# Kernel tuning notes

Hardware: AMD Instinct MI355X
Metric: run time of the kernel (lower is better)

Reference implementation:

```python
"""Hybrid chunk-causal streaming encoder trunk, DEPTH layers, final RMSNorm.

Input  x: (BATCH, SEQ, D_MODEL) float32.  Output: (BATCH, SEQ, D_MODEL).
Even layers: parallel head groups of multi-head latent attention (MLA, low-rank
q / kv compression + decoupled rotary key, block-causal chunk mask) and
stick-breaking attention (no softmax, no positions, strictly causal), sharing one
combined input projection and one output projection (outputs concatenated).
Odd layers: chunked band attention (own chunk + 8 previous chunks) with a learned
per-head bias indexed by clipped relative distance.
Every layer: pre-RMSNorm -> mixer -> residual add, pre-RMSNorm -> SwiGLU -> residual add.
"""
import functools
import jax, jax.numpy as jnp
from jax import lax

D_MODEL = 1024
BATCH = 8
SEQ = 2048
DEPTH = 2

CHUNK = 64
Q_BLOCK = 128
MLA_HEADS = 8
MLA_NOPE = 64
MLA_ROPE = 32
MLA_V = 64
Q_LORA = 384
KV_LORA = 256
ROPE_THETA = 10000.0
SB_HEADS = 8
SB_DIM = 64
C_HEADS = 16
C_DIM = 64
LEFT_CHUNKS = 8
BAND = (LEFT_CHUNKS + 1) * CHUNK
REL_CLIP = 256
D_FF = -(-8 * D_MODEL // (3 * 256)) * 256
EVEN_IN = Q_LORA + KV_LORA + MLA_ROPE + 3 * SB_HEADS * SB_DIM
MIX_EVEN = MLA_HEADS * MLA_V + SB_HEADS * SB_DIM
MIX_ODD = C_HEADS * C_DIM
N_EVEN = (DEPTH + 1) // 2
N_ODD = DEPTH // 2
RMS_EPS = 1e-6


def rms_norm(x, g):
    x32 = x.astype(jnp.float32)
    y = x32 * lax.rsqrt(jnp.mean(x32 * x32, axis=-1, keepdims=True) + RMS_EPS)
    return (y * g.astype(jnp.float32)).astype(x.dtype)


def rope_tables(seq, dim):
    pos = jnp.arange(seq, dtype=jnp.float32)
    inv_freq = ROPE_THETA ** (-jnp.arange(0, dim, 2, dtype=jnp.float32) / dim)
    ang = pos[:, None] * inv_freq[None, :]
    return jnp.cos(ang), jnp.sin(ang)


def apply_rope(x, cos, sin):
    half = x.shape[-1] // 2
    c, s = cos.astype(x.dtype), sin.astype(x.dtype)
    x1, x2 = x[..., :half], x[..., half:]
    return jnp.concatenate([x1 * c - x2 * s, x2 * c + x1 * s], axis=-1)


def swiglu(u, w_gate, w_up, w_down):
    return (jax.nn.silu(u @ w_gate) * (u @ w_up)) @ w_down


def mla_stick_breaking_mixer(u, w_in, g_cq, w_uq, g_ckv, w_ukv, w_out):
    """Parallel head groups: MLA (8 heads) | stick-breaking (8 heads). u: (B,S,D)."""
    bsz, seq, _ = u.shape
    proj = u @ w_in
    o1 = Q_LORA
    o2 = o1 + KV_LORA
    o3 = o2 + MLA_ROPE
    nb = SB_HEADS * SB_DIM
    c_q, c_kv, k_r = proj[..., :o1], proj[..., o1:o2], proj[..., o2:o3]
    q_b = proj[..., o3:o3 + nb].reshape(bsz, seq, SB_HEADS, SB_DIM)
    k_b = proj[..., o3 + nb:o3 + 2 * nb].reshape(bsz, seq, SB_HEADS, SB_DIM)
    v_b = proj[..., o3 + 2 * nb:].reshape(bsz, seq, SB_HEADS, SB_DIM)

    cos, sin = rope_tables(seq, MLA_ROPE)
    q_a = (rms_norm(c_q, g_cq) @ w_uq).reshape(bsz, seq, MLA_HEADS, MLA_NOPE + MLA_ROPE)
    q_a = jnp.concatenate([q_a[..., :MLA_NOPE],
                           apply_rope(q_a[..., MLA_NOPE:], cos[:, None, :], sin[:, None, :])], axis=-1)
    kv = (rms_norm(c_kv, g_ckv) @ w_ukv).reshape(bsz, seq, MLA_HEADS, MLA_NOPE + MLA_V)
    k_rope = apply_rope(k_r, cos, sin)
    k_a = jnp.concatenate([kv[..., :MLA_NOPE],
                           jnp.broadcast_to(k_rope[:, :, None, :], (bsz, seq, MLA_HEADS, MLA_ROPE))], axis=-1)
    v_a = kv[..., MLA_NOPE:]
    scale_a = (MLA_NOPE + MLA_ROPE) ** -0.5
    scale_b = SB_DIM ** -0.5

    outs_a, outs_b = [], []
    for blk in range(seq // Q_BLOCK):
        t0 = blk * Q_BLOCK
        kend = t0 + Q_BLOCK
        t_pos = t0 + jnp.arange(Q_BLOCK)[:, None]
        s_pos = jnp.arange(kend)[None, :]
        s_a = jnp.einsum('bqhd,bkhd->bhqk', q_a[:, t0:kend], k_a[:, :kend]).astype(jnp.float32) * scale_a
        chunk_ok = (s_pos // CHUNK) <= (t_pos // CHUNK)
        p_a = jax.nn.softmax(jnp.where(chunk_ok, s_a, -jnp.inf), axis=-1)
        outs_a.append(jnp.einsum('bhqk,bkhd->bqhd', p_a.astype(v_a.dtype), v_a[:, :kend]))
        z = jnp.einsum('bqhd,bkhd->bhqk', q_b[:, t0:kend], k_b[:, :kend]).astype(jnp.float32) * scale_b
        before = s_pos < t_pos
        log_keep = jnp.where(before, jax.nn.log_sigmoid(-z), 0.0)
        log_between = lax.cumsum(log_keep, axis=3, reverse=True) - log_keep
        w_b = jnp.where(before, jnp.exp(jax.nn.log_sigmoid(z) + log_between), 0.0)
        outs_b.append(jnp.einsum('bhqk,bkhd->bqhd', w_b.astype(v_b.dtype), v_b[:, :kend]))

    o_a = jnp.concatenate(outs_a, axis=1).reshape(bsz, seq, MLA_HEADS * MLA_V)
    o_b = jnp.concatenate(outs_b, axis=1).reshape(bsz, seq, SB_HEADS * SB_DIM)
    return jnp.concatenate([o_a, o_b], axis=-1) @ w_out


def chunk_band_mixer(u, w_qkv, rel_bias, w_out):
    """Each chunk attends to itself and the previous LEFT_CHUNKS chunks. u: (B,S,D)."""
    bsz, seq, _ = u.shape
    n_chunks = seq // CHUNK
    qkv = (u @ w_qkv).reshape(bsz, n_chunks, CHUNK, 3, C_HEADS, C_DIM)
    q, k, v = qkv[:, :, :, 0], qkv[:, :, :, 1], qkv[:, :, :, 2]
    pad = ((0, 0), (LEFT_CHUNKS, 0), (0, 0), (0, 0), (0, 0))
    k_p = jnp.pad(k, pad)
    v_p = jnp.pad(v, pad)
    scores = jnp.concatenate(
        [jnp.einsum('bnqhd,bnkhd->bnhqk', q, k_p[:, i:i + n_chunks]) for i in range(LEFT_CHUNKS + 1)],
        axis=-1).astype(jnp.float32) * (C_DIM ** -0.5)
    q_in = jnp.arange(CHUNK)[:, None]
    j = jnp.arange(BAND)[None, :]
    rel = (LEFT_CHUNKS - j // CHUNK) * CHUNK + q_in - j % CHUNK
    bias = rel_bias[:, jnp.clip(rel, -REL_CLIP, REL_CLIP) + REL_CLIP]
    valid = (jnp.arange(n_chunks)[:, None] - LEFT_CHUNKS + j // CHUNK) >= 0
    scores = scores + bias.astype(jnp.float32)[None, None]
    p = jax.nn.softmax(jnp.where(valid[None, :, None, None, :], scores, -jnp.inf), axis=-1).astype(v.dtype)
    parts = [jnp.einsum('bnhqk,bnkhd->bnqhd', p[..., i * CHUNK:(i + 1) * CHUNK], v_p[:, i:i + n_chunks])
             for i in range(LEFT_CHUNKS + 1)]
    o = functools.reduce(jnp.add, parts)
    return o.reshape(bsz, seq, MIX_ODD) @ w_out


def setup_inputs(seed: int = 0) -> dict:
    key = jax.random.key(seed)
    ks = jax.random.split(key, 17)
    f32 = jnp.float32

    def nrm(k, shape, fan_in):
        return jax.random.normal(k, shape, f32) * (fan_in ** -0.5)

    def gain(k, shape):
        return 1.0 + 0.05 * jax.random.normal(k, shape, f32)

    return {
        "x": jax.random.normal(ks[0], (BATCH, SEQ, D_MODEL), f32),
        "ev_w_in": nrm(ks[1], (N_EVEN, D_MODEL, EVEN_IN), D_MODEL),
        "ev_g_cq": gain(ks[2], (N_EVEN, Q_LORA)),
        "ev_w_uq": nrm(ks[3], (N_EVEN, Q_LORA, MLA_HEADS * (MLA_NOPE + MLA_ROPE)), Q_LORA),
        "ev_g_ckv": gain(ks[4], (N_EVEN, KV_LORA)),
        "ev_w_ukv": nrm(ks[5], (N_EVEN, KV_LORA, MLA_HEADS * (MLA_NOPE + MLA_V)), KV_LORA),
        "ev_w_out": nrm(ks[6], (N_EVEN, MIX_EVEN, D_MODEL), MIX_EVEN),
        "od_w_qkv": nrm(ks[7], (N_ODD, D_MODEL, 3 * MIX_ODD), D_MODEL),
        "od_rel_bias": 0.1 * jax.random.normal(ks[8], (N_ODD, C_HEADS, 2 * REL_CLIP + 1), f32),
        "od_w_out": nrm(ks[9], (N_ODD, MIX_ODD, D_MODEL), MIX_ODD),
        "g_mix": gain(ks[10], (DEPTH, D_MODEL)),
        "g_ffn": gain(ks[11], (DEPTH, D_MODEL)),
        "w_gate": nrm(ks[12], (DEPTH, D_MODEL, D_FF), D_MODEL),
        "w_up": nrm(ks[13], (DEPTH, D_MODEL, D_FF), D_MODEL),
        "w_down": nrm(ks[14], (DEPTH, D_FF, D_MODEL), D_FF),
        "g_final": gain(ks[15], (D_MODEL,)),
    }


def reference(x, ev_w_in, ev_g_cq, ev_w_uq, ev_g_ckv, ev_w_ukv, ev_w_out,
              od_w_qkv, od_rel_bias, od_w_out, g_mix, g_ffn, w_gate, w_up, w_down, g_final):
    h = x
    for layer in range(DEPTH):
        u = rms_norm(h, g_mix[layer])
        if layer % 2 == 0:
            i = layer // 2
            h = h + mla_stick_breaking_mixer(u, ev_w_in[i], ev_g_cq[i], ev_w_uq[i],
                                             ev_g_ckv[i], ev_w_ukv[i], ev_w_out[i])
        else:
            i = layer // 2
            h = h + chunk_band_mixer(u, od_w_qkv[i], od_rel_bias[i], od_w_out[i])
        u = rms_norm(h, g_ffn[layer])
        h = h + swiglu(u, w_gate[layer], w_up[layer], w_down[layer])
    return rms_norm(h, g_final)
```

## Files before the change

### kernel.hip

```cpp
#include <hip/hip_runtime.h>
#include <hip/hip_cooperative_groups.h>
#include <cstdio>
#include <cstdint>
namespace cg = cooperative_groups;
#define REP_MLA 1
#define REP_SB 1
#define REP_BAND 1
#define REP_GU 1

#define LAS __attribute__((address_space(3)))
typedef unsigned short bf16_t;
typedef short bf16x8 __attribute__((ext_vector_type(8)));
typedef float f32x4 __attribute__((ext_vector_type(4)));
typedef float f32x2 __attribute__((ext_vector_type(2)));
typedef unsigned u32x4 __attribute__((ext_vector_type(4)));
typedef unsigned u32x2 __attribute__((ext_vector_type(2)));

constexpr int MTOK = 16384, SEQ = 2048, DM = 1024, DFF = 2816;
constexpr int NPROJ = 2208, NPROJ_P = 2304;
constexpr int C_CKV = 384, C_KR = 640, C_QB = 672, C_KB = 1184, C_VB = 1696;
constexpr int NQA = 768, NKVA = 1024, NQKV = 3072;
constexpr float RMS_EPS = 1e-6f;
constexpr float LOG2E = 1.4426950408889634f;
constexpr float QSCALE_A = 0.10206207261596577f * LOG2E;
constexpr float QSCALE_C = 0.125f * LOG2E;

constexpr size_t KiB = 1024, MiB = 1u << 20;
constexpr size_t WS_SSQ = 216 * MiB;
constexpr size_t WS_ROPE = 512 * KiB;
constexpr size_t WS_CTL = 768 * KiB, CTL_BYTES = 32 * KiB; constexpr int CW_PANEL = 4096;
constexpr size_t WS_WIN = 1 * MiB;
constexpr size_t WS_WUQ = WS_WIN + (size_t)NPROJ_P * DM * 2;
constexpr size_t WS_WUKV = WS_WUQ + (size_t)NQA * 384 * 2;
constexpr size_t WS_WO0 = WS_WUKV + (size_t)NKVA * 256 * 2;
constexpr size_t WS_WGU0 = WS_WO0 + (size_t)DM * DM * 2;
constexpr size_t WS_WD0 = WS_WGU0 + (size_t)2 * DFF * DM * 2;
constexpr size_t WS_WQKV = WS_WD0 + (size_t)DM * DFF * 2;
constexpr size_t WS_WO1 = WS_WQKV + (size_t)NQKV * DM * 2;
constexpr size_t WS_WGU1 = WS_WO1 + (size_t)DM * DM * 2;
constexpr size_t WS_WD1 = WS_WGU1 + (size_t)2 * DFF * DM * 2;
constexpr size_t WS_WEND = WS_WD1 + (size_t)DM * DFF * 2;
constexpr size_t WS_HB = 50 * MiB;
constexpr size_t WS_A = 82 * MiB;
constexpr size_t WS_ATT = 178 * MiB;
constexpr size_t WS_SSQP = 210 * MiB;
constexpr size_t WS_END = 218 * MiB;
static_assert(WS_WEND <= WS_HB, "weights fit");
constexpr size_t OUT_QA = 0, OUT_KVA = 24 * MiB;

constexpr int NTHREADS = 512;
constexpr int LDS_BYTES = 147456;

__device__ __forceinline__ unsigned cvt_pk_bf16(float lo, float hi) { unsigned r; asm volatile("v_cvt_pk_bf16_f32 %0, %1, %2" : "=v"(r) : "v"(lo), "v"(hi)); return r; }
__device__ __forceinline__ float bflo(unsigned w) { return __uint_as_float(w << 16); }
__device__ __forceinline__ float bfhi(unsigned w) { return __uint_as_float(w & 0xffff0000u); }
__device__ __forceinline__ void unpack8(const u32x4 w, float* f) {
    f[0] = bflo(w.x); f[1] = bfhi(w.x); f[2] = bflo(w.y); f[3] = bfhi(w.y); f[4] = bflo(w.z); f[5] = bfhi(w.z); f[6] = bflo(w.w); f[7] = bfhi(w.w);
}
__device__ __forceinline__ float wave_sum(float v) {
#pragma unroll
    for (int o = 1; o < 64; o <<= 1) v += __shfl_xor(v, o);
    return v;
}
__device__ __forceinline__ float dot4(const f32x4 a) { return (a[0] * a[0] + a[1] * a[1]) + (a[2] * a[2] + a[3] * a[3]); }

struct Unit { int pm, pn; };
typedef unsigned long long u64;
__device__ __forceinline__ u64 ssq_fix(float s) { const unsigned hi = (unsigned)s; const unsigned lo = (unsigned)((s - (float)hi) * 4294967296.0f); return ((u64)hi << 32) | (u64)lo; }
__device__ __forceinline__ float ssq_val(const u64 v) { return (float)(unsigned)(v >> 32) + (float)(unsigned)v * 2.3283064365386963e-10f; }
__device__ __forceinline__ float ssq_get(const u64* p, int row) { return ssq_val(p[row]); }
__device__ __forceinline__ void ssq_add(u64* p, int row, float s) { atomicAdd(p + row, ssq_fix(s)); }


template <int MODE> struct EpiScale {
    static constexpr bool PERM = false, AFTER_DRAIN = false;
    bf16_t* O; int ldc; const u64* ssq_in; float inv_n; u64* ssq_a; u64* ssq_b; const f32x2* rope;
    __device__ __forceinline__ void operator()(const f32x4 (&acc)[2][2][4][2], const Unit& u, int wr, int wc, int fr, int fq) const {
        const int cb0 = u.pn * 256 + wc * 32;
        u64 sv[2][4];
#pragma unroll
        for (int ai = 0; ai < 2; ++ai)
#pragma unroll
            for (int m = 0; m < 4; ++m) sv[ai][m] = ssq_in[u.pm * 256 + ai * 128 + wr * 64 + m * 16 + fr];
#pragma unroll
        for (int ai = 0; ai < 2; ++ai)
#pragma unroll
            for (int m = 0; m < 4; ++m) {
                const int row = u.pm * 256 + ai * 128 + wr * 64 + m * 16 + fr;
                const float r = rsqrtf(ssq_val(sv[ai][m]) * inv_n + RMS_EPS);
                const int pos = row & (SEQ - 1);
#pragma unroll
                for (int bj = 0; bj < 2; ++bj) {
                    const int cb = cb0 + 128 * bj;
                    float sc = r;
                    if (MODE == 1) sc *= QSCALE_A;
                    if (MODE == 3) { if (cb < 1024) sc *= QSCALE_C; }
                    f32x4 v0 = acc[ai][bj][m][0] * sc, v1 = acc[ai][bj][m][1] * sc;
                    bool ropeg = false;
                    if (MODE == 0) ropeg = (cb == C_KR);
                    if (MODE == 1) ropeg = ((cb % 96) == 64);
                    if (ropeg) {
#pragma unroll
                        for (int j = 0; j < 4; ++j) { const f32x2 cs = rope[pos * 16 + 4 * fq + j]; const float x1 = v0[j], x2 = v1[j]; v0[j] = x1 * cs.x - x2 * cs.y; v1[j] = x2 * cs.x + x1 * cs.y; }
                    }
                    if (MODE == 0) {
                        if (cb < C_KR) { float s = dot4(v0) + dot4(v1); s += __shfl_xor(s, 16); s += __shfl_xor(s, 32); if (fq == 0) ssq_add(cb < C_CKV ? ssq_a : ssq_b, row, s); }
// ... 44 lines not shown
struct EpiSwiglu {
    static constexpr bool PERM = true, AFTER_DRAIN = false;
    bf16_t* O; const u64* ssq_in;
    __device__ __forceinline__ void operator()(const f32x4 (&acc)[2][2][4][2], const Unit& u, int wr, int wc, int fr, int fq) const {
        u64 sv[2][4];
#pragma unroll
        for (int ai = 0; ai < 2; ++ai)
#pragma unroll
            for (int m = 0; m < 4; ++m) sv[ai][m] = ssq_in[u.pm * 256 + ai * 128 + wr * 64 + m * 16 + fr];
#pragma unroll
        for (int ai = 0; ai < 2; ++ai)
#pragma unroll
            for (int m = 0; m < 4; ++m) {
                const int row = u.pm * 256 + ai * 128 + wr * 64 + m * 16 + fr;
                const float r = rsqrtf(ssq_val(sv[ai][m]) * (1.0f / DM) + RMS_EPS);
                float a[8];
#pragma unroll
                for (int n = 0; n < 2; ++n)
#pragma unroll
                    for (int j = 0; j < 4; ++j) { const float g = acc[ai][0][m][n][j] * r, uu = acc[ai][1][m][n][j] * r; a[4 * n + j] = g * __builtin_amdgcn_rcpf(1.0f + __expf(-g)) * uu; }
                u32x4 w; w.x = cvt_pk_bf16(a[0], a[1]); w.y = cvt_pk_bf16(a[2], a[3]); w.z = cvt_pk_bf16(a[4], a[5]); w.w = cvt_pk_bf16(a[6], a[7]);
                *(u32x4*)(O + (size_t)row * DFF + u.pn * 128 + wc * 32 + 8 * fq) = w;
            }
    }
};

struct EpiFinal {
    static constexpr bool PERM = false, AFTER_DRAIN = true;
    const bf16_t* hb; u64* ssq; unsigned* cnt; const float* gfin; float* out;
    __device__ __forceinline__ void operator()(const f32x4 (&)[2][2][4][2], const Unit&, int, int, int, int) const {}
    __device__ __forceinline__ void fused(f32x4 (&acc)[2][2][4][2], const Unit& u, int wr, int wc, int fr, int fq, LAS unsigned char*, int, int) const {
#pragma unroll
        for (int ai = 0; ai < 2; ++ai) {
            u32x2 b[4][2][2];
#pragma unroll
            for (int m = 0; m < 4; ++m)
#pragma unroll
                for (int bj = 0; bj < 2; ++bj)
#pragma unroll
                    for (int n = 0; n < 2; ++n) b[m][bj][n] = *(const u32x2*)(hb + (size_t)(u.pm * 256 + ai * 128 + wr * 64 + m * 16 + fr) * DM + u.pn * 256 + bj * 128 + wc * 32 + 16 * n + 4 * fq);
#pragma unroll
            for (int m = 0; m < 4; ++m) {
                const int row = u.pm * 256 + ai * 128 + wr * 64 + m * 16 + fr;
                float s = 0.f;
#pragma unroll
                for (int bj = 0; bj < 2; ++bj)
#pragma unroll
                    for (int n = 0; n < 2; ++n) {
                        const f32x4 a = acc[ai][bj][m][n]; const u32x2 bb = b[m][bj][n];
                        f32x4 h; h[0] = bflo(bb.x) + a[0]; h[1] = bfhi(bb.x) + a[1]; h[2] = bflo(bb.y) + a[2]; h[3] = bfhi(bb.y) + a[3];
                        acc[ai][bj][m][n] = h; s += dot4(h);
                    }
                s += __shfl_xor(s, 16); s += __shfl_xor(s, 32);
                if (fq == 0) ssq_add(ssq, row, s);
            }
            asm volatile("" ::: "memory");
        }
        asm volatile("s_waitcnt vmcnt(0)" ::: "memory");
        __syncthreads();
        if (threadIdx.x == 0) {
            unsigned* c = cnt + 16 * u.pm;
            __hip_atomic_fetch_add(c, 1u, __ATOMIC_RELEASE, __HIP_MEMORY_SCOPE_AGENT);
            unsigned sp = 0;
            while (__hip_atomic_load(c, __ATOMIC_RELAXED, __HIP_MEMORY_SCOPE_AGENT) < 4u) { __builtin_amdgcn_s_sleep(1); if (++sp > (1u << 22)) break; }
            __builtin_amdgcn_fence(__ATOMIC_ACQUIRE, "agent");
            asm volatile("s_waitcnt vmcnt(0)" ::: "memory");
        }
        __syncthreads();
        u64 sv[2][4];
#pragma unroll
        for (int ai = 0; ai < 2; ++ai)
#pragma unroll
            for (int m = 0; m < 4; ++m) sv[ai][m] = __hip_atomic_load(ssq + (u.pm * 256 + ai * 128 + wr * 64 + m * 16 + fr), __ATOMIC_RELAXED, __HIP_MEMORY_SCOPE_AGENT);
        f32x4 g4[2][2];
#pragma unroll
        for (int bj = 0; bj < 2; ++bj)
#pragma unroll
            for (int n = 0; n < 2; ++n) g4[bj][n] = *(const f32x4*)(gfin + u.pn * 256 + bj * 128 + wc * 32 + 16 * n + 4 * fq);
#pragma unroll
        for (int ai = 0; ai < 2; ++ai)
#pragma unroll
            for (int m = 0; m < 4; ++m) {
                const int row = u.pm * 256 + ai * 128 + wr * 64 + m * 16 + fr;
                const float r = rsqrtf(ssq_val(sv[ai][m]) * (1.0f / DM) + RMS_EPS);
#pragma unroll
                for (int bj = 0; bj < 2; ++bj)
#pragma unroll
                    for (int n = 0; n < 2; ++n) *(f32x4*)(out + (size_t)row * DM + u.pn * 256 + bj * 128 + wc * 32 + 16 * n + 4 * fq) = acc[ai][bj][m][n] * r * g4[bj][n];
            }
    }
};

__host__ __device__ __forceinline__ int perm32(int rho) { const int n = rho >> 4, i = rho & 15; return 8 * (i >> 2) + 4 * n + (i & 3); }
template <class Epi>
__device__ __forceinline__ void gemm_naive(const bf16_t* A, int lda, const bf16_t* Bt, int ldb, int nM, int nN, int K, const Epi& E) {
    constexpr bool PERM = Epi::PERM;
    const int tid = threadIdx.x, wid = tid >> 6, lane = tid & 63, wr = wid >> 2, wc = wid & 3, fr = lane & 15, fq = lane >> 4;
    for (int unit = blockIdx.x; unit < nM * nN; unit += gridDim.x) {
        Unit u; u.pm = unit / nN; u.pn = unit % nN;
        f32x4 acc[2][2][4][2];
#pragma unroll
        for (int a = 0; a < 2; ++a)
#pragma unroll
            for (int b = 0; b < 2; ++b)
#pragma unroll
                for (int m = 0; m < 4; ++m)
#pragma unroll
// ... 145 lines not shown
        if constexpr (ALIGN_EPI) { if (wr == 1) PG8_BAR; }
    }
    PG8_WAIT_V(0);
    if constexpr (!ALIGN_EPI) { if (wr == 0) PG8_BAR; }
    PG8_BAR;
    if constexpr (Epi::AFTER_DRAIN) { E.fused(acc, cur, wr, wc, fr, fq, lds, wid, lane); S.done(cur); }
#undef PG8_SA
#undef PG8_SB
#undef PG8_STAGE
#undef PG8_LDA
#undef PG8_LDB
#undef PG8_MMA
#undef PG8_WAIT_V
#undef PG8_WAIT_L
#undef PG8_BAR
#undef PG8_SCHED
}
template <class Epi>
__device__ __forceinline__ void gemm_fast(LAS unsigned char* lds, const bf16_t* A, int lda, const bf16_t* Bt, int ldb, int M, int N, int K, const Epi& E) {
    Gemm g{A, Bt, M, N, K, lda, ldb}; StaticOrder S; S.init(M, N, (int)gridDim.x, (int)blockIdx.x);
    gemm_phase<Epi, StaticOrder, !Epi::AFTER_DRAIN, true>(lds, g, S, E);
}

__device__ __forceinline__ void p0_item(const float* W, int K, int N, const float* g, bf16_t* WT, int ldt, int mode, LAS float* scr, int item, int lane) {
    const int nblk = N / 32, kb = item / nblk, nb = item % nblk, k0 = 64 * kb, n0 = 32 * nb;
    { const int kr = lane >> 3, ch = lane & 7; f32x4 v[8];
#pragma unroll
      for (int i = 0; i < 8; ++i) v[i] = *(const f32x4*)(W + (size_t)(k0 + 8 * i + kr) * N + n0 + 4 * ch);
#pragma unroll
      for (int i = 0; i < 8; ++i) { const int kk = 8 * i + kr; const float gs = g ? g[k0 + kk] : 1.0f; LAS float* d = scr + kk * 33 + 4 * ch; d[0] = v[i][0] * gs; d[1] = v[i][1] * gs; d[2] = v[i][2] * gs; d[3] = v[i][3] * gs; } }
    asm volatile("s_waitcnt lgkmcnt(0)" ::: "memory");
    const int c = lane & 7;
#pragma unroll
    for (int j = 0; j < 4; ++j) {
        const int n = (lane >> 3) + 8 * j; const LAS float* s = scr + (8 * c) * 33 + n;
        u32x4 o; o.x = cvt_pk_bf16(s[0 * 33], s[1 * 33]); o.y = cvt_pk_bf16(s[2 * 33], s[3 * 33]); o.z = cvt_pk_bf16(s[4 * 33], s[5 * 33]); o.w = cvt_pk_bf16(s[6 * 33], s[7 * 33]);
        const int nn = n0 + n; const int row = (mode == 0) ? nn : ((nn >> 7) * 256 + (mode == 2 ? 128 : 0) + (nn & 127));
        *(u32x4*)(WT + (size_t)row * ldt + k0 + 8 * c) = o;
    }
    asm volatile("s_waitcnt lgkmcnt(0)" ::: "memory");
}


typedef float f32x16 __attribute__((ext_vector_type(16)));
constexpr int AT_VSTR = 72;
constexpr int AT_KBUF = 64 * 104 * 2, AT_VBUF = 64 * AT_VSTR * 2;
constexpr int AT_OFF_K = 0, AT_OFF_V = 2 * AT_KBUF, AT_OFF_BIAS = 2 * AT_KBUF + 2 * AT_VBUF, AT_OFF_FLAG = AT_OFF_BIAS + 2304;
__device__ __forceinline__ int crow16(int r, int hi) { return (r & 3) + 8 * (r >> 2) + 4 * hi; }
__device__ __forceinline__ int vperm(int key) { const int k16 = key & 15; return (key & ~15) + 8 * ((k16 >> 2) & 1) + 4 * (k16 >> 3) + (k16 & 3); }
__device__ __forceinline__ bf16x8 pack8(float a0, float a1, float a2, float a3, float a4, float a5, float a6, float a7) {
    u32x4 w; w.x = cvt_pk_bf16(a0, a1); w.y = cvt_pk_bf16(a2, a3); w.z = cvt_pk_bf16(a4, a5); w.w = cvt_pk_bf16(a6, a7); return __builtin_bit_cast(bf16x8, w);
}

__device__ __forceinline__ float max3f(float a, float b, float c) { float r; asm("v_max3_f32 %0, %1, %2, %3" : "=v"(r) : "v"(a), "v"(b), "v"(c)); return r; }
template <int MODE>
__device__ __forceinline__ void attn_unit(LAS unsigned char* lds, int q0, const bf16_t* Qp, int ldq, const bf16_t* Kp, int ldk, const bf16_t* Krp, int ldkr, const bf16_t* Vp, int ldv, bf16_t* Op, const float* bias_g) {
    constexpr int DQK = (MODE == 0) ? 96 : 64, NDD = DQK / 16, KSTR = DQK + 8;
    int tid_ = threadIdx.x; asm volatile("" : "+v"(tid_));
    const int tid = tid_, lane = tid & 63, wid = __builtin_amdgcn_readfirstlane(tid >> 6), l31 = lane & 31, hi = lane >> 5;
    const int t0w = q0 + 32 * wid, trow = t0w + l31, nq = t0w >> 6;
    LAS float* biasl = (LAS float*)(lds + AT_OFF_BIAS);
    LAS int* flags = (LAS int*)(lds + AT_OFF_FLAG);
    if (MODE == 2) { for (int i = tid; i < 513; i += NTHREADS) biasl[i] = bias_g[i] * LOG2E; }
    bf16x8 qf[NDD];
#pragma unroll
    for (int dd = 0; dd < NDD; ++dd) qf[dd] = *(const bf16x8*)(Qp + (size_t)trow * ldq + 16 * dd + 8 * hi);
    f32x16 o0, o1;
#pragma unroll
    for (int r = 0; r < 16; ++r) { o0[r] = 0.f; o1[r] = 0.f; }
    float mref = 0.f, lrow = 0.f, carry = 0.f; bool first = true;
    f32x16 negm;
#pragma unroll
    for (int r = 0; r < 16; ++r) negm[r] = 0.f;
    const int kt_hi = (q0 + 255) >> 6;
    int kt_lo = 0; if (MODE == 2) { kt_lo = (q0 >> 6) - 8; if (kt_lo < 0) kt_lo = 0; }
    const int nt = kt_hi - kt_lo + 1;
    const int skey = tid >> 3, sch = tid & 7, rkey = tid >> 2, rch = tid & 3;
    const int vcol = vperm(lane);
    u32x4 kreg, krreg, vreg;
#define AT_KT(i) ((MODE == 1) ? (kt_hi - (i)) : (kt_lo + (i)))
#define AT_LOAD(kt) do { const size_t kb_ = (size_t)(kt) * 64; \
        kreg = *(const u32x4*)(Kp + (kb_ + skey) * ldk + sch * 8); \
        if (MODE == 0) { if (tid < 256) krreg = *(const u32x4*)(Krp + (kb_ + rkey) * ldkr + rch * 8); } \
        vreg = *(const u32x4*)(Vp + (kb_ + lane) * ldv + wid * 8); } while (0)
#define AT_STORE(bufi) do { LAS bf16_t* Ks_ = (LAS bf16_t*)(lds + AT_OFF_K + (bufi) * AT_KBUF); LAS bf16_t* Vt_ = (LAS bf16_t*)(lds + AT_OFF_V + (bufi) * AT_VBUF); \
        *(LAS u32x4*)(Ks_ + skey * KSTR + sch * 8) = kreg; \
        if (MODE == 0) { if (tid < 256) *(LAS u32x4*)(Ks_ + rkey * KSTR + 64 + rch * 8) = krreg; } \
        LAS bf16_t* vd_ = Vt_ + (wid * 8) * AT_VSTR + vcol; \
        vd_[0 * AT_VSTR] = (bf16_t)(vreg.x & 0xffffu); vd_[1 * AT_VSTR] = (bf16_t)(vreg.x >> 16); vd_[2 * AT_VSTR] = (bf16_t)(vreg.y & 0xffffu); vd_[3 * AT_VSTR] = (bf16_t)(vreg.y >> 16); \
        vd_[4 * AT_VSTR] = (bf16_t)(vreg.z & 0xffffu); vd_[5 * AT_VSTR] = (bf16_t)(vreg.z >> 16); vd_[6 * AT_VSTR] = (bf16_t)(vreg.w & 0xffffu); vd_[7 * AT_VSTR] = (bf16_t)(vreg.w >> 16); } while (0)
    AT_LOAD(AT_KT(0)); AT_STORE(0);
    __syncthreads();
    for (int i = 0; i < nt; ++i) {
        const int kt = AT_KT(i);
        if (i + 1 < nt) AT_LOAD(AT_KT(i + 1));
        bool part;
        if (MODE == 0) part = (kt <= nq);
        else if (MODE == 1) part = (64 * kt <= t0w + 30);
        else part = (kt <= nq) && (kt >= nq - 8);
        if (part) {
            const LAS bf16_t* Ks = (const LAS bf16_t*)(lds + AT_OFF_K + (i & 1) * AT_KBUF); const LAS bf16_t* Vt = (const LAS bf16_t*)(lds + AT_OFF_V + (i & 1) * AT_VBUF);
            f32x16 p0, p1;
            if (MODE == 1) {
#pragma unroll
                for (int r = 0; r < 16; ++r) { p0[r] = 0.f; p1[r] = 0.f; }
            } else { p0 = negm; p1 = negm; }
#pragma unroll
            for (int dd = 0; dd < NDD; ++dd) {
                const bf16x8 a0 = *(const LAS bf16x8*)(Ks + l31 * KSTR + 16 * dd + 8 * hi), a1 = *(const LAS bf16x8*)(Ks + (32 + l31) * KSTR + 16 * dd + 8 * hi);
                p0 = __builtin_amdgcn_mfma_f32_32x32x16_bf16(a0, qf[dd], p0, 0, 0, 0); p1 = __builtin_amdgcn_mfma_f32_32x32x16_bf16(a1, qf[dd], p1, 0, 0, 0);
            }
            if (MODE != 1) {
                if (MODE == 2) {
                    if (nq - kt >= 5) { const float cb = biasl[512];
#pragma unroll
                        for (int r = 0; r < 16; ++r) { p0[r] += cb; p1[r] += cb; }
                    } else {
                        const int relb = trow - 64 * kt - 4 * hi;
#pragma unroll
                        for (int r = 0; r < 16; ++r) {
                            int rel0 = relb - ((r & 3) + 8 * (r >> 2)); int rel1 = rel0 - 32;
                            rel0 = rel0 > 256 ? 256 : rel0; rel1 = rel1 > 256 ? 256 : rel1;
                            p0[r] += biasl[256 + rel0]; p1[r] += biasl[256 + rel1];
                        }
                    }
                }
                float mx = max3f(p0[0], p1[0], p0[1]);
#pragma unroll
                for (int r = 1; r < 15; r += 2) { mx = max3f(mx, p1[r], p0[r + 1]); mx = max3f(mx, p1[r + 1], p0[(r + 2 > 15) ? 15 : (r + 2)]); }
                mx = fmaxf(mx, p1[15]);
                mx = fmaxf(mx, __shfl_xor(mx, 32));
                if (first || __any(mx > 8.0f)) {
                    const float dl = first ? mx : fmaxf(mx, 0.f);
                    mref += dl;
#pragma unroll
                    for (int r = 0; r < 16; ++r) { p0[r] -= dl; p1[r] -= dl; }
                    if (!first) { const float f = __builtin_amdgcn_exp2f(-dl); lrow *= f;
#pragma unroll
                        for (int r = 0; r < 16; ++r) { o0[r] *= f; o1[r] *= f; } }
#pragma unroll
                    for (int r = 0; r < 16; ++r) negm[r] = -mref;
                    first = false;
                }
                float rs = 0.f;
#pragma unroll
                for (int r = 0; r < 16; ++r) { p0[r] = __builtin_amdgcn_exp2f(p0[r]); p1[r] = __builtin_amdgcn_exp2f(p1[r]); rs += p0[r] + p1[r]; }
                lrow += rs;
            } else {
                const bool need_mask = (64 * kt + 63 >= t0w);
                const int kvb = 64 * kt + 4 * hi;
                float gs[8], lkq0[16], lkq1[16];
#pragma unroll
                for (int g = 0; g < 8; ++g) {
                    float s4 = 0.f;
#pragma unroll
                    for (int c = 0; c < 4; ++c) {
                        const int r = 4 * (g & 3) + c;
                        const float z2 = ((g < 4) ? p0[r] : p1[r]) * (0.125f * LOG2E);
                        const float sp2 = fmaxf(z2, 0.f) + __builtin_amdgcn_logf(1.0f + __builtin_amdgcn_exp2f(-fabsf(z2)));
                        const bool valid = !need_mask || (kvb + 8 * g + c < trow);
                        const float lk = valid ? -sp2 : 0.f;
                        const float ls = valid ? (z2 - sp2) : -1e30f;
                        if (g < 4) { p0[r] = ls; } else { p1[r] = ls; }
                        s4 += lk;
                        if (g < 4) { lkq0[r] = lk; } else { lkq1[r] = lk; }
                    }
                    gs[g] = s4;
                }
                float run = 0.f, after[8];
#pragma unroll
                for (int g = 7; g >= 0; --g) { const float pg = __shfl_xor(gs[g], 32); after[g] = run + (hi == 0 ? pg : 0.f); run += gs[g] + pg; }
#pragma unroll
                for (int g = 0; g < 8; ++g) {
                    float suf = carry + after[g];
#pragma unroll
                    for (int c = 3; c >= 0; --c) {
                        const int r = 4 * (g & 3) + c;
                        if (g < 4) { p0[r] = __builtin_amdgcn_exp2f(p0[r] + suf); suf += lkq0[r]; } else { p1[r] = __builtin_amdgcn_exp2f(p1[r] + suf); suf += lkq1[r]; }
                    }
                }
                carry += run;
            }
            const bf16x8 pb0 = pack8(p0[0], p0[1], p0[2], p0[3], p0[4], p0[5], p0[6], p0[7]), pb1 = pack8(p0[8], p0[9], p0[10], p0[11], p0[12], p0[13], p0[14], p0[15]);
            const bf16x8 pb2 = pack8(p1[0], p1[1], p1[2], p1[3], p1[4], p1[5], p1[6], p1[7]), pb3 = pack8(p1[8], p1[9], p1[10], p1[11], p1[12], p1[13], p1[14], p1[15]);
            const LAS bf16_t* v0p = Vt + l31 * AT_VSTR + 8 * hi; const LAS bf16_t* v1p = Vt + (32 + l31) * AT_VSTR + 8 * hi;
            o0 = __builtin_amdgcn_mfma_f32_32x32x16_bf16(*(const LAS bf16x8*)(v0p + 0), pb0, o0, 0, 0, 0);  o1 = __builtin_amdgcn_mfma_f32_32x32x16_bf16(*(const LAS bf16x8*)(v1p + 0), pb0, o1, 0, 0, 0);
            o0 = __builtin_amdgcn_mfma_f32_32x32x16_bf16(*(const LAS bf16x8*)(v0p + 16), pb1, o0, 0, 0, 0); o1 = __builtin_amdgcn_mfma_f32_32x32x16_bf16(*(const LAS bf16x8*)(v1p + 16), pb1, o1, 0, 0, 0);
            o0 = __builtin_amdgcn_mfma_f32_32x32x16_bf16(*(const LAS bf16x8*)(v0p + 32), pb2, o0, 0, 0, 0); o1 = __builtin_amdgcn_mfma_f32_32x32x16_bf16(*(const LAS bf16x8*)(v1p + 32), pb2, o1, 0, 0, 0);
            o0 = __builtin_amdgcn_mfma_f32_32x32x16_bf16(*(const LAS bf16x8*)(v0p + 48), pb3, o0, 0, 0, 0); o1 = __builtin_amdgcn_mfma_f32_32x32x16_bf16(*(const LAS bf16x8*)(v1p + 48), pb3, o1, 0, 0, 0);
        }
        if (i + 1 < nt) AT_STORE((i + 1) & 1);
        if (MODE == 1) { const int done = __all(carry < -151.0f) ? 1 : 0; if (lane == 0) flags[(i & 1) * 8 + wid] = done; }
        __syncthreads();
        if (MODE == 1) {
            int alld = 1;
#pragma unroll
            for (int w8 = 0; w8 < 8; ++w8) alld &= flags[(i & 1) * 8 + w8];
            if (alld) break;
        }
    }
    if (MODE == 1) __syncthreads();
    float inv = 1.0f;
    if (MODE != 1) { const float lt = lrow + __shfl_xor(lrow, 32); inv = 1.0f / lt; }
    bf16_t* orow = Op + (size_t)trow * DM + 4 * hi;
#pragma unroll
    for (int g = 0; g < 4; ++g) {
        u32x2 w0, w1;
        w0.x = cvt_pk_bf16(o0[4 * g] * inv, o0[4 * g + 1] * inv); w0.y = cvt_pk_bf16(o0[4 * g + 2] * inv, o0[4 * g + 3] * inv);
        w1.x = cvt_pk_bf16(o1[4 * g] * inv, o1[4 * g + 1] * inv); w1.y = cvt_pk_bf16(o1[4 * g + 2] * inv, o1[4 * g + 3] * inv);
        *(u32x2*)(orow + 8 * g) = w0; *(u32x2*)(orow + 32 + 8 * g) = w1;
    }
#undef AT_KT
#undef AT_LOAD
#undef AT_STORE
}


#define XB_TMO      128
#define XB_XCNT(j)  (256  + 64 * (j))
#define XB_XSUB(j)  (1280 + 64 * (j))
#define XB_XGEN(j)  (2304 + 64 * (j))
#define XB_TOP      3328
#define XB_TOPGEN   3392
#define XCD_BAR_WORDS 3456
#define XB_SPIN_CAP (1u << 18)
__device__ __forceinline__ unsigned xb_ld(unsigned* p)              { return __hip_atomic_load(p, __ATOMIC_RELAXED, __HIP_MEMORY_SCOPE_AGENT); }
__device__ __forceinline__ unsigned xb_add(unsigned* p, unsigned v) { return __hip_atomic_fetch_add(p, v, __ATOMIC_RELAXED, __HIP_MEMORY_SCOPE_AGENT); }
__device__ __forceinline__ unsigned xb_xcc_id() { return (unsigned)__builtin_amdgcn_s_getreg((3 << 11) | 20) & 0xFu; }
#define XB_SPIN(cond, bar) do { unsigned _sp = 0; while (cond) { __builtin_amdgcn_s_sleep(1); \
    if ((++_sp & 255u) == 0u) { if (xb_ld(&(bar)[XB_TMO])) break; if (_sp > XB_SPIN_CAP) { atomicAdd(&(bar)[XB_TMO], 1u); break; } } } } while (0)
struct XcdBarrier { unsigned* bar; unsigned x; volatile LAS unsigned* st; };
__device__ __forceinline__ XcdBarrier xcd_barrier_post(unsigned* bar, volatile LAS unsigned* st) {
    XcdBarrier b; b.bar = bar; b.x = xb_xcc_id(); b.st = st;
    if (threadIdx.x == 0) (void)xb_add(&bar[XB_XCNT(b.x)], 1u);
    return b;
}
__device__ __forceinline__ void xcd_barrier_complete(unsigned* bar, unsigned x, unsigned& nloc, unsigned& nx) {
    const unsigned G = gridDim.x * gridDim.y * gridDim.z;
    unsigned sum, cnt, mine, sp = 0u;
    for (;;) {
        sum = 0u; cnt = 0u; mine = 0u;
#pragma unroll
// ... 207 lines not shown
            const int pos = i >> 4, fi = i & 15;
            const float inv_freq = __builtin_amdgcn_exp2f(-(float)fi * (13.287712379549449f / 16.0f));
            const float ang = (float)pos * inv_freq;
            float tr = ang * 0.15915494309189535f; tr -= floorf(tr);
            rope[i] = (f32x2){__builtin_amdgcn_cosf(tr), __builtin_amdgcn_sinf(tr)};
        }
        for (int m = gw; m < MTOK; m += NGW) {
            const f32x4* xr = (const f32x4*)(x + (size_t)m * DM) + lane; f32x4 v[4]; float s = 0.f;
#pragma unroll
            for (int j = 0; j < 4; ++j) { v[j] = xr[64 * j]; s += dot4(v[j]); }
            s = wave_sum(s);
            if (lane == 0) ssq[m] = ssq_fix(s);
#pragma unroll
            for (int j = 0; j < 4; ++j) { u32x2 w; w.x = cvt_pk_bf16(v[j][0], v[j][1]); w.y = cvt_pk_bf16(v[j][2], v[j][3]); *((u32x2*)(HB + (size_t)m * DM) + lane + 64 * j) = w; }
        }
    }
    GRID_SYNC();
    { EpiScale<0> E{PROJ, NPROJ_P, ssq, 1.0f / DM, ssq + MTOK, ssq + 2 * MTOK, rope}; GEMM(HB, DM, Win, DM, MTOK, NPROJ_P, DM, E); }
    CONV_TAIL(64, CV_R0, CV_R1);
    GRID_SYNC();
    { EpiScale<1> E{QA, NQA, ssq + MTOK, 1.0f / 384, nullptr, nullptr, rope}; GEMM(PROJ, NPROJ_P, Wuq, 384, MTOK, NQA, 384, E); }
    { EpiScale<2> E{KVA, NKVA, ssq + 2 * MTOK, 1.0f / 256, nullptr, nullptr, rope}; GEMM(PROJ + C_CKV, NPROJ_P, Wukv, 256, MTOK, NKVA, 256, E); }
    GRID_SYNC();
#ifdef NAIVE_ATTN
    attn_mla_naive(QA, KVA, PROJ, ATT);
    attn_sb_naive(PROJ, ATT);
#else
    for (int u = vcu; u < 256; u += G) {
        const int bh = u >> 2, j = u & 3, b = bh >> 3, h = bh & 7;
        const size_t rb = (size_t)b * SEQ;
        for (int k = 0; k < 2 * REP_MLA; ++k) { const int qt = (k & 1) ? 7 - j : j;
            attn_unit<0>(ldsp, 256 * qt, QA + rb * NQA + h * 96, NQA, KVA + rb * NKVA + h * 128, NKVA, PROJ + rb * NPROJ_P + C_KR, NPROJ_P, KVA + rb * NKVA + h * 128 + 64, NKVA, ATT + rb * DM + h * 64, nullptr); }
        for (int k = 0; k < 2 * REP_SB; ++k) { const int qt = (k & 1) ? 7 - j : j;
            attn_unit<1>(ldsp, 256 * qt, PROJ + rb * NPROJ_P + C_QB + h * 64, NPROJ_P, PROJ + rb * NPROJ_P + C_KB + h * 64, NPROJ_P, nullptr, 0, PROJ + rb * NPROJ_P + C_VB + h * 64, NPROJ_P, ATT + rb * DM + 512 + h * 64, nullptr); }
    }
#endif
    GRID_SYNC();
    { EpiResid E{HB, ssq + 3 * MTOK}; GEMM(ATT, DM, Wo0, DM, MTOK, DM, DM, E); }
    GRID_SYNC();
    for (int rep = 0; rep < REP_GU; ++rep) { EpiSwiglu E{ACT, ssq + 3 * MTOK}; GEMM(HB, DM, Wgu0, DM, MTOK, 2 * DFF, DM, E); }
    CONV_TAIL(128, CV_R1, CV_NITEMS);
    GRID_SYNC();
    { EpiResid E{HB, ssq + 4 * MTOK}; GEMM(ACT, DFF, Wd0, DFF, MTOK, DM, DFF, E); }
    GRID_SYNC();
    { EpiScale<3> E{QKV, NQKV, ssq + 4 * MTOK, 1.0f / DM, nullptr, nullptr, rope}; GEMM(HB, DM, Wqkv, DM, MTOK, NQKV, DM, E); }
    GRID_SYNC();
#ifdef NAIVE_ATTN
    attn_band_naive(QKV, args.in[8], ATT);
#else
    for (int u = vcu; u < 256; u += G) {
        const int bh = u >> 1, half = u & 1, b = bh >> 4, h = bh & 15;
        const size_t rb = (size_t)b * SEQ;
        for (int k = 0; k < 4 * REP_BAND; ++k)
            attn_unit<2>(ldsp, 256 * (4 * half + (k & 3)), QKV + rb * NQKV + h * 64, NQKV, QKV + rb * NQKV + 1024 + h * 64, NQKV, nullptr, 0, QKV + rb * NQKV + 2048 + h * 64, NQKV, ATT + rb * DM + h * 64, args.in[8] + h * 513);
    }
#endif
    GRID_SYNC();
    { EpiResid E{HB, ssq + 5 * MTOK}; GEMM(ATT, DM, Wo1, DM, MTOK, DM, DM, E); }
    GRID_SYNC();
    { EpiSwiglu E{ACT, ssq + 5 * MTOK}; GEMM(HB, DM, Wgu1, DM, MTOK, 2 * DFF, DM, E); }
    GRID_SYNC();
    if (G == 256) {
        EpiFinal E{HB, ssq + 6 * MTOK, (unsigned*)(args.ws + WS_CTL) + CW_PANEL, args.in[15], out};
        gemm_fast((LAS unsigned char*)lds, ACT, DFF, Wd1, DFF, MTOK, DM, DFF, E);
        return;
    }
    { EpiResid E{HB, ssq + 6 * MTOK}; GEMM(ACT, DFF, Wd1, DFF, MTOK, DM, DFF, E); }
    GRID_SYNC();
    {
        const int tid = threadIdx.x, lane = tid & 63, wave = __builtin_amdgcn_readfirstlane(tid >> 6); (void)tid;
        const int gw = blockIdx.x * 8 + wave, NGW = G * 8;
        const f32x4* gf = (const f32x4*)args.in[15] + lane;
        for (int m = gw; m < MTOK; m += NGW) {
            const float r = rsqrtf(ssq_get(ssq + 6 * MTOK, m) * (1.0f / DM) + RMS_EPS);
            f32x4* p = (f32x4*)(out + (size_t)m * DM) + lane; const u32x2* hp = (const u32x2*)(HB + (size_t)m * DM) + lane;
#pragma unroll
            for (int j = 0; j < 4; ++j) { const u32x2 hv = hp[64 * j]; const f32x4 g4 = gf[64 * j]; f32x4 o; o[0] = bflo(hv.x) * r * g4[0]; o[1] = bfhi(hv.x) * r * g4[1]; o[2] = bflo(hv.y) * r * g4[2]; o[3] = bfhi(hv.y) * r * g4[3]; p[64 * j] = o; }
        }
    }
}

extern "C" void kernel_launch(void* const* d_in, const int* in_sizes, int n_in, void* d_out, int out_size, void* d_ws, size_t ws_size, hipStream_t stream) {
    static int grid = 0;
    if (grid == 0) {
        int dev = 0, cus = 0, per_cu = 0;
        hipGetDevice(&dev);
        hipDeviceGetAttribute(&cus, hipDeviceAttributeMultiprocessorCount, dev);
        hipFuncSetAttribute((const void*)fwd_megakernel, hipFuncAttributeMaxDynamicSharedMemorySize, LDS_BYTES);
        hipOccupancyMaxActiveBlocksPerMultiprocessor(&per_cu, (const void*)fwd_megakernel, NTHREADS, LDS_BYTES);
        if (per_cu < 1) per_cu = 1;
        if (per_cu > 1) per_cu = 1;
        grid = cus * per_cu;
        if (n_in != 16 || out_size != MTOK * DM || ws_size < WS_END) { fprintf(stderr, "kernel_launch: unexpected shapes n_in %d out %d ws %zu\n", n_in, out_size, ws_size); }
    }
    Args a{};
    for (int i = 0; i < 16; ++i) a.in[i] = (const float*)d_in[i];
    a.out = (float*)d_out; a.ws = (unsigned char*)d_ws;
    hipMemsetAsync((char*)d_ws + WS_CTL, 0, CTL_BYTES, stream);
    void* kargs[] = {&a};
    hipError_t e = hipLaunchCooperativeKernel((const void*)fwd_megakernel, dim3(grid), dim3(NTHREADS), kargs, LDS_BYTES, stream);
    if (e != hipSuccess) fprintf(stderr, "cooperative launch failed: %s (grid %d)\n", hipGetErrorString(e), grid);
}
```

Measured before the change: 1.089 ms.

## Prefetch K/V LDS fragments in attention, use builtin conversions, interleave band query blocks

The attention inner loop now loads K fragments into registers before the QK MFMAs, issues the remaining K loads after the first MFMA, and loads all V fragments before the softmax. Scheduling barriers keep the LDS latency overlapped with compute. Inline asm for bf16 packing and max3 is swapped for compiler builtins, so the compiler can schedule them freely. The band attention now interleaves the query blocks handled by the two halves, which changes load balance, and the ssq atomic keeps its return value live. The cost is higher register pressure from the extra fragment arrays.

```diff
diff --git a/kernel.hip b/kernel.hip
--- a/kernel.hip
+++ b/kernel.hip
@@ -51,7 +51,8 @@
 constexpr int NTHREADS = 512;
 constexpr int LDS_BYTES = 147456;
 
-__device__ __forceinline__ unsigned cvt_pk_bf16(float lo, float hi) { unsigned r; asm volatile("v_cvt_pk_bf16_f32 %0, %1, %2" : "=v"(r) : "v"(lo), "v"(hi)); return r; }
+typedef __bf16 bf16x2_t __attribute__((ext_vector_type(2)));
+__device__ __forceinline__ unsigned cvt_pk_bf16(float lo, float hi) { const f32x2 v = {lo, hi}; const bf16x2_t b = __builtin_convertvector(v, bf16x2_t); return __builtin_bit_cast(unsigned, b); }
 __device__ __forceinline__ float bflo(unsigned w) { return __uint_as_float(w << 16); }
 __device__ __forceinline__ float bfhi(unsigned w) { return __uint_as_float(w & 0xffff0000u); }
 __device__ __forceinline__ void unpack8(const u32x4 w, float* f) {
@@ -202,7 +203,7 @@
                         acc[ai][bj][m][n] = h; s += dot4(h);
                     }
                 s += __shfl_xor(s, 16); s += __shfl_xor(s, 32);
-                if (fq == 0) ssq_add(ssq, row, s);
+                if (fq == 0) { const u64 prev = atomicAdd(ssq + row, ssq_fix(s)); asm volatile("" :: "v"(prev)); }
             }
             asm volatile("" ::: "memory");
         }
@@ -454,7 +455,7 @@
     u32x4 w; w.x = cvt_pk_bf16(a0, a1); w.y = cvt_pk_bf16(a2, a3); w.z = cvt_pk_bf16(a4, a5); w.w = cvt_pk_bf16(a6, a7); return __builtin_bit_cast(bf16x8, w);
 }
 
-__device__ __forceinline__ float max3f(float a, float b, float c) { float r; asm("v_max3_f32 %0, %1, %2, %3" : "=v"(r) : "v"(a), "v"(b), "v"(c)); return r; }
+__device__ __forceinline__ float max3f(float a, float b, float c) { return __builtin_fmaxf(__builtin_fmaxf(a, b), c); }
 template <int MODE>
 __device__ __forceinline__ void attn_unit(LAS unsigned char* lds, int q0, const bf16_t* Qp, int ldq, const bf16_t* Kp, int ldk, const bf16_t* Krp, int ldkr, const bf16_t* Vp, int ldv, bf16_t* Op, const float* bias_g) {
     constexpr int DQK = (MODE == 0) ? 96 : 64, NDD = DQK / 16, KSTR = DQK + 8;
@@ -507,11 +508,23 @@
 #pragma unroll
                 for (int r = 0; r < 16; ++r) { p0[r] = 0.f; p1[r] = 0.f; }
             } else { p0 = negm; p1 = negm; }
-#pragma unroll
-            for (int dd = 0; dd < NDD; ++dd) {
-                const bf16x8 a0 = *(const LAS bf16x8*)(Ks + l31 * KSTR + 16 * dd + 8 * hi), a1 = *(const LAS bf16x8*)(Ks + (32 + l31) * KSTR + 16 * dd + 8 * hi);
-                p0 = __builtin_amdgcn_mfma_f32_32x32x16_bf16(a0, qf[dd], p0, 0, 0, 0); p1 = __builtin_amdgcn_mfma_f32_32x32x16_bf16(a1, qf[dd], p1, 0, 0, 0);
-            }
+            bf16x8 ka[NDD], kb[NDD], va[4], vb[4];
+            constexpr int NH = (NDD > 4) ? 4 : NDD;
+#pragma unroll
+            for (int dd = 0; dd < NH; ++dd) { ka[dd] = *(const LAS bf16x8*)(Ks + l31 * KSTR + 16 * dd + 8 * hi); kb[dd] = *(const LAS bf16x8*)(Ks + (32 + l31) * KSTR + 16 * dd + 8 * hi); }
+            __builtin_amdgcn_sched_barrier(0);
+#pragma unroll
+            for (int dd = 0; dd < NH; ++dd) { p0 = __builtin_amdgcn_mfma_f32_32x32x16_bf16(ka[dd], qf[dd], p0, 0, 0, 0); p1 = __builtin_amdgcn_mfma_f32_32x32x16_bf16(kb[dd], qf[dd], p1, 0, 0, 0);
+                if (dd == 0) {
+#pragma unroll
+                    for (int d2 = NH; d2 < NDD; ++d2) { ka[d2] = *(const LAS bf16x8*)(Ks + l31 * KSTR + 16 * d2 + 8 * hi); kb[d2] = *(const LAS bf16x8*)(Ks + (32 + l31) * KSTR + 16 * d2 + 8 * hi); }
+                } }
+#pragma unroll
+            for (int dd = NH; dd < NDD; ++dd) { p0 = __builtin_amdgcn_mfma_f32_32x32x16_bf16(ka[dd], qf[dd], p0, 0, 0, 0); p1 = __builtin_amdgcn_mfma_f32_32x32x16_bf16(kb[dd], qf[dd], p1, 0, 0, 0); }
+            __builtin_amdgcn_sched_barrier(0);
+#pragma unroll
+            for (int jj = 0; jj < 4; ++jj) { va[jj] = *(const LAS bf16x8*)(Vt + l31 * AT_VSTR + 8 * hi + 16 * jj); vb[jj] = *(const LAS bf16x8*)(Vt + (32 + l31) * AT_VSTR + 8 * hi + 16 * jj); }
+            __builtin_amdgcn_sched_barrier(0);
             if (MODE != 1) {
                 if (MODE == 2) {
                     if (nq - kt >= 5) { const float cb = biasl[512];
@@ -585,11 +598,10 @@
             }
             const bf16x8 pb0 = pack8(p0[0], p0[1], p0[2], p0[3], p0[4], p0[5], p0[6], p0[7]), pb1 = pack8(p0[8], p0[9], p0[10], p0[11], p0[12], p0[13], p0[14], p0[15]);
             const bf16x8 pb2 = pack8(p1[0], p1[1], p1[2], p1[3], p1[4], p1[5], p1[6], p1[7]), pb3 = pack8(p1[8], p1[9], p1[10], p1[11], p1[12], p1[13], p1[14], p1[15]);
-            const LAS bf16_t* v0p = Vt + l31 * AT_VSTR + 8 * hi; const LAS bf16_t* v1p = Vt + (32 + l31) * AT_VSTR + 8 * hi;
-            o0 = __builtin_amdgcn_mfma_f32_32x32x16_bf16(*(const LAS bf16x8*)(v0p + 0), pb0, o0, 0, 0, 0);  o1 = __builtin_amdgcn_mfma_f32_32x32x16_bf16(*(const LAS bf16x8*)(v1p + 0), pb0, o1, 0, 0, 0);
-            o0 = __builtin_amdgcn_mfma_f32_32x32x16_bf16(*(const LAS bf16x8*)(v0p + 16), pb1, o0, 0, 0, 0); o1 = __builtin_amdgcn_mfma_f32_32x32x16_bf16(*(const LAS bf16x8*)(v1p + 16), pb1, o1, 0, 0, 0);
-            o0 = __builtin_amdgcn_mfma_f32_32x32x16_bf16(*(const LAS bf16x8*)(v0p + 32), pb2, o0, 0, 0, 0); o1 = __builtin_amdgcn_mfma_f32_32x32x16_bf16(*(const LAS bf16x8*)(v1p + 32), pb2, o1, 0, 0, 0);
-            o0 = __builtin_amdgcn_mfma_f32_32x32x16_bf16(*(const LAS bf16x8*)(v0p + 48), pb3, o0, 0, 0, 0); o1 = __builtin_amdgcn_mfma_f32_32x32x16_bf16(*(const LAS bf16x8*)(v1p + 48), pb3, o1, 0, 0, 0);
+            o0 = __builtin_amdgcn_mfma_f32_32x32x16_bf16(va[0], pb0, o0, 0, 0, 0); o1 = __builtin_amdgcn_mfma_f32_32x32x16_bf16(vb[0], pb0, o1, 0, 0, 0);
+            o0 = __builtin_amdgcn_mfma_f32_32x32x16_bf16(va[1], pb1, o0, 0, 0, 0); o1 = __builtin_amdgcn_mfma_f32_32x32x16_bf16(vb[1], pb1, o1, 0, 0, 0);
+            o0 = __builtin_amdgcn_mfma_f32_32x32x16_bf16(va[2], pb2, o0, 0, 0, 0); o1 = __builtin_amdgcn_mfma_f32_32x32x16_bf16(vb[2], pb2, o1, 0, 0, 0);
+            o0 = __builtin_amdgcn_mfma_f32_32x32x16_bf16(va[3], pb3, o0, 0, 0, 0); o1 = __builtin_amdgcn_mfma_f32_32x32x16_bf16(vb[3], pb3, o1, 0, 0, 0);
         }
         if (i + 1 < nt) AT_STORE((i + 1) & 1);
         if (MODE == 1) { const int done = __all(carry < -151.0f) ? 1 : 0; if (lane == 0) flags[(i & 1) * 8 + wid] = done; }
@@ -903,7 +915,7 @@
         const int bh = u >> 1, half = u & 1, b = bh >> 4, h = bh & 15;
         const size_t rb = (size_t)b * SEQ;
         for (int k = 0; k < 4 * REP_BAND; ++k)
-            attn_unit<2>(ldsp, 256 * (4 * half + (k & 3)), QKV + rb * NQKV + h * 64, NQKV, QKV + rb * NQKV + 1024 + h * 64, NQKV, nullptr, 0, QKV + rb * NQKV + 2048 + h * 64, NQKV, ATT + rb * DM + h * 64, args.in[8] + h * 513);
+            attn_unit<2>(ldsp, 256 * (2 * (k & 3) + half), QKV + rb * NQKV + h * 64, NQKV, QKV + rb * NQKV + 1024 + h * 64, NQKV, nullptr, 0, QKV + rb * NQKV + 2048 + h * 64, NQKV, ATT + rb * DM + h * 64, args.in[8] + h * 513);
     }
 #endif
     GRID_SYNC();
```

New measurement: 1.078 ms. About the same (-1.0%).
